# Kernel optimization log

Hardware: AMD Instinct MI355X
Metric: run time of the kernel (lower is better)

Reference implementation:

```python
"""Hybrid bidirectional encoder trunk, interleaving gated linear attention (GLA) layers
and multi-head latent attention (MLA) layers, each wrapped by a macaron pair of
half-step SwiGLU FFNs with adaLN shift/scale/gate conditioning.

Inputs:
  x_prompt (BATCH, SEQ, D_MODEL), x_sample (DEC_BATCH, DEC_SEQ, D_MODEL)
  c_prompt (BATCH, D_MODEL), c_sample (DEC_BATCH, D_MODEL)
  shared weights (see setup_inputs)
Outputs: (y_prompt (BATCH, SEQ, D_MODEL), y_sample (DEC_BATCH, DEC_SEQ, D_MODEL))
"""
import jax, jax.numpy as jnp
from jax import lax

D_MODEL = 1024
BATCH = 16
SEQ = 4096
DEPTH = 4
DEC_BATCH = 4
DEC_SEQ = 8192

N_MIXERS = 2
N_GLA_LAYERS = (DEPTH + N_MIXERS - 1) // N_MIXERS
N_MLA_LAYERS = DEPTH // N_MIXERS
D_FF = 2816
RES_HALF = 0.5
N_MOD = 9
EPS = 1e-6
GLA_HEADS = 4
GLA_DK = D_MODEL // 2 // GLA_HEADS
GLA_DV = D_MODEL // GLA_HEADS
GLA_GATE_RANK = 16
GLA_TAU = 16.0
GLA_CHUNK = 64
GLA_QK = GLA_HEADS * GLA_DK
GLA_VR = GLA_HEADS * GLA_DV
GLA_IN = 2 * GLA_QK + 2 * GLA_VR + 2 * GLA_GATE_RANK
MLA_HEADS = 8
MLA_NOPE = 128
MLA_ROPE = 64
MLA_V = 128
MLA_Q_RANK = 256
MLA_KV_RANK = 128
MLA_IN = MLA_Q_RANK + MLA_KV_RANK + MLA_ROPE
ROPE_THETA = 10000.0
Q_BLOCK = 128


def rms_norm(x, g):
    xf = x.astype(jnp.float32)
    y = xf * lax.rsqrt(jnp.mean(xf * xf, axis=-1, keepdims=True) + EPS)
    return (y * g.astype(jnp.float32)).astype(x.dtype)


def modulate(h, shift, scale):
    return h * (1 + scale[:, None, :]) + shift[:, None, :]


def swiglu_ffn(h, w_gate, w_up, w_down):
    return (jax.nn.silu(h @ w_gate) * (h @ w_up)) @ w_down


def gla_chunked(q, k, v, log_a):
    '''One-direction chunked gated linear attention.
    q, k, log_a: (B,H,S,dk) float32; v: (B,H,S,dv) float32 -> (B,H,S,dv).
    o_i = q_i^T sum_{j<=i} diag(prod_{m=j+1..i} a_m) k_j v_j^T'''
    B, H, S, dk = q.shape
    dv = v.shape[-1]
    n = S // GLA_CHUNK

    def chunks(t):
        return t.reshape(B, H, n, GLA_CHUNK, t.shape[-1])

    q, k, v, log_a = chunks(q), chunks(k), chunks(v), chunks(log_a)
    b = lax.cumsum(log_a, axis=3)
    b_last = b[:, :, :, -1:, :]
    q_in = q * jnp.exp(b)
    k_in = k * jnp.exp(-b)
    k_out = k * jnp.exp(b_last - b)
    lower_tri = jnp.tril(jnp.ones((GLA_CHUNK, GLA_CHUNK), dtype=bool))
    a = jnp.einsum('bhnid,bhnjd->bhnij', q_in, k_in)
    a = jnp.where(lower_tri, a, 0.0)
    o_intra = jnp.einsum('bhnij,bhnjv->bhniv', a, v)

    def step(state, inp):
        q_c, k_c, v_c, decay = inp
        o_c = jnp.einsum('bhid,bhdv->bhiv', q_c, state)
        state = state * decay[..., None] + jnp.einsum('bhjd,bhjv->bhdv', k_c, v_c)
        return state, o_c

    decay = jnp.exp(b_last[:, :, :, 0, :])
    xs = (jnp.moveaxis(q_in, 2, 0), jnp.moveaxis(k_out, 2, 0),
          jnp.moveaxis(v, 2, 0), jnp.moveaxis(decay, 2, 0))
    state0 = jnp.zeros((B, H, dk, dv), jnp.float32)
    _, o_inter = lax.scan(step, state0, xs)
    o = o_intra + jnp.moveaxis(o_inter, 0, 2)
    return o.reshape(B, H, S, dv)


def gla_mixer(h, w_in, w_gate_up, b_gate, g_norm, w_out):
    '''Bidirectional GLA: shared q/k/v/output-gate, separate forward/backward decay gates.'''
    B, S, _ = h.shape
    proj = h @ w_in
    cuts = [GLA_QK, 2 * GLA_QK, 2 * GLA_QK + GLA_VR, 2 * GLA_QK + 2 * GLA_VR,
            2 * GLA_QK + 2 * GLA_VR + GLA_GATE_RANK]
    q, k, v, r, a_fwd, a_bwd = jnp.split(proj, cuts, axis=-1)

    def heads(t, d):
        return t.reshape(B, S, GLA_HEADS, d).transpose(0, 2, 1, 3).astype(jnp.float32)

    q = heads(q, GLA_DK) * (GLA_DK ** -0.5)
    k = heads(k, GLA_DK)
    v = heads(v, GLA_DV)

    def log_gate(a_low, w_up, b):
        logits = (a_low @ w_up + b).astype(jnp.float32)
        return heads(jax.nn.log_sigmoid(logits) / GLA_TAU, GLA_DK)

    la_fwd = log_gate(a_fwd, w_gate_up[0], b_gate[0])
    la_bwd = log_gate(a_bwd, w_gate_up[1], b_gate[1])
    o_fwd = gla_chunked(q, k, v, la_fwd)
    flip = lambda t: jnp.flip(t, axis=2)
    o_bwd = flip(gla_chunked(flip(q), flip(k), flip(v), flip(la_bwd)))
    o = (o_fwd + o_bwd).transpose(0, 2, 1, 3)
    o = rms_norm(o, g_norm).reshape(B, S, GLA_VR).astype(h.dtype)
    return (jax.nn.silu(r) * o) @ w_out


def rope_tables(S):
    inv = 1.0 / (ROPE_THETA ** (jnp.arange(0, MLA_ROPE, 2, dtype=jnp.float32) / MLA_ROPE))
    ang = jnp.arange(S, dtype=jnp.float32)[:, None] * inv[None, :]
    return jnp.cos(ang)[:, None, :], jnp.sin(ang)[:, None, :]


def apply_rope(x, cos, sin):
    half = MLA_ROPE // 2
    x1, x2 = x[..., :half], x[..., half:]
    out = jnp.concatenate([x1 * cos - x2 * sin, x1 * sin + x2 * cos], axis=-1)
    return out.astype(x.dtype)


def mla_mixer(h, w_in, g_q, g_kv, w_uq, w_ukv, w_out):
    '''Multi-head latent attention: low-rank q and kv latents, decoupled shared rotary key,
    dense bidirectional softmax attention swept over 128-query blocks.'''
    B, S, _ = h.shape
    c_q, c_kv, k_rope = jnp.split(h @ w_in, [MLA_Q_RANK, MLA_Q_RANK + MLA_KV_RANK], axis=-1)
    c_q = rms_norm(c_q, g_q)
    c_kv = rms_norm(c_kv, g_kv)
    q = (c_q @ w_uq).reshape(B, S, MLA_HEADS, MLA_NOPE + MLA_ROPE)
    q_nope, q_rope = q[..., :MLA_NOPE], q[..., MLA_NOPE:]
    kv = (c_kv @ w_ukv).reshape(B, S, MLA_HEADS, MLA_NOPE + MLA_V)
    k_nope, v = kv[..., :MLA_NOPE], kv[..., MLA_NOPE:]
    cos, sin = rope_tables(S)
    q_rope = apply_rope(q_rope, cos, sin)
    k_rope = apply_rope(k_rope[:, :, None, :], cos, sin)[:, :, 0, :]
    scale = (MLA_NOPE + MLA_ROPE) ** -0.5
    nb = S // Q_BLOCK

    def blocks(t):
        return jnp.moveaxis(t.reshape(B, nb, Q_BLOCK, MLA_HEADS, t.shape[-1]), 1, 0)

    def attend(qs):
        qn, qr = qs
        s = (jnp.einsum('bqhd,bkhd->bhqk', qn, k_nope, preferred_element_type=jnp.float32)
             + jnp.einsum('bqhr,bkr->bhqk', qr, k_rope, preferred_element_type=jnp.float32)) * scale
        p = jax.nn.softmax(s, axis=-1).astype(v.dtype)
        return jnp.einsum('bhqk,bkhd->bqhd', p, v)

    o = lax.map(attend, (blocks(q_nope), blocks(q_rope)))
    o = jnp.moveaxis(o, 0, 1).reshape(B, S, MLA_HEADS * MLA_V)
    return o @ w_out


def trunk(x, c, ada_w, ada_b, norm_g, ffn_w_gate, ffn_w_up, ffn_w_down,
          gla_w_in, gla_w_gate_up, gla_b_gate, gla_g_norm, gla_w_out,
          mla_w_in, mla_g_q, mla_g_kv, mla_w_uq, mla_w_ukv, mla_w_out,
          final_ada_w, final_ada_b, final_g):
    c_act = jax.nn.silu(c)
    for i in range(DEPTH):
        mod = c_act @ ada_w[i] + ada_b[i]
        s1, sc1, g1, sm, scm, gm, s2, sc2, g2 = jnp.split(mod, N_MOD, axis=-1)
        h = modulate(rms_norm(x, norm_g[i, 0]), s1, sc1)
        x = x + RES_HALF * g1[:, None, :] * swiglu_ffn(h, ffn_w_gate[i, 0], ffn_w_up[i, 0], ffn_w_down[i, 0])
        h = modulate(rms_norm(x, norm_g[i, 1]), sm, scm)
        j = i // N_MIXERS
        if i % N_MIXERS == 0:
            y = gla_mixer(h, gla_w_in[j], gla_w_gate_up[j], gla_b_gate[j], gla_g_norm[j], gla_w_out[j])
        else:
            y = mla_mixer(h, mla_w_in[j], mla_g_q[j], mla_g_kv[j], mla_w_uq[j], mla_w_ukv[j], mla_w_out[j])
        x = x + gm[:, None, :] * y
        h = modulate(rms_norm(x, norm_g[i, 2]), s2, sc2)
        x = x + RES_HALF * g2[:, None, :] * swiglu_ffn(h, ffn_w_gate[i, 1], ffn_w_up[i, 1], ffn_w_down[i, 1])
    fin_shift, fin_scale = jnp.split(c_act @ final_ada_w + final_ada_b, 2, axis=-1)
    return modulate(rms_norm(x, final_g), fin_shift, fin_scale)


def setup_inputs(seed: int = 0) -> dict:
    key = jax.random.key(seed)
    ks = jax.random.split(key, 24)
    f32 = jnp.float32

    def w(k, shape, fan_in):
        return jax.random.normal(k, shape, f32) * (fan_in ** -0.5)

    def gain(k, shape):
        return 1.0 + 0.02 * jax.random.normal(k, shape, f32)

    def bias(k, shape):
        return 0.02 * jax.random.normal(k, shape, f32)

    D = D_MODEL
    return {
        'x_prompt': jax.random.normal(ks[0], (BATCH, SEQ, D), f32),
        'x_sample': jax.random.normal(ks[1], (DEC_BATCH, DEC_SEQ, D), f32),
        'c_prompt': jax.random.normal(ks[2], (BATCH, D), f32),
        'c_sample': jax.random.normal(ks[3], (DEC_BATCH, D), f32),
        'ada_w': w(ks[4], (DEPTH, D, N_MOD * D), D),
        'ada_b': bias(ks[5], (DEPTH, N_MOD * D)),
        'norm_g': gain(ks[6], (DEPTH, 3, D)),
        'ffn_w_gate': w(ks[7], (DEPTH, 2, D, D_FF), D),
        'ffn_w_up': w(ks[8], (DEPTH, 2, D, D_FF), D),
        'ffn_w_down': w(ks[9], (DEPTH, 2, D_FF, D), D_FF),
        'gla_w_in': w(ks[10], (N_GLA_LAYERS, D, GLA_IN), D),
        'gla_w_gate_up': w(ks[11], (N_GLA_LAYERS, 2, GLA_GATE_RANK, GLA_QK), GLA_GATE_RANK),
        'gla_b_gate': bias(ks[12], (N_GLA_LAYERS, 2, GLA_QK)),
        'gla_g_norm': gain(ks[13], (N_GLA_LAYERS, GLA_DV)),
        'gla_w_out': w(ks[14], (N_GLA_LAYERS, GLA_VR, D), GLA_VR),
        'mla_w_in': w(ks[15], (N_MLA_LAYERS, D, MLA_IN), D),
        'mla_g_q': gain(ks[16], (N_MLA_LAYERS, MLA_Q_RANK)),
        'mla_g_kv': gain(ks[17], (N_MLA_LAYERS, MLA_KV_RANK)),
        'mla_w_uq': w(ks[18], (N_MLA_LAYERS, MLA_Q_RANK, MLA_HEADS * (MLA_NOPE + MLA_ROPE)), MLA_Q_RANK),
        'mla_w_ukv': w(ks[19], (N_MLA_LAYERS, MLA_KV_RANK, MLA_HEADS * (MLA_NOPE + MLA_V)), MLA_KV_RANK),
        'mla_w_out': w(ks[20], (N_MLA_LAYERS, MLA_HEADS * MLA_V, D), MLA_HEADS * MLA_V),
        'final_ada_w': w(ks[21], (D, 2 * D), D),
        'final_ada_b': bias(ks[22], (2 * D,)),
        'final_g': gain(ks[23], (D,)),
    }


def reference(x_prompt, x_sample, c_prompt, c_sample, ada_w, ada_b, norm_g,
              ffn_w_gate, ffn_w_up, ffn_w_down,
              gla_w_in, gla_w_gate_up, gla_b_gate, gla_g_norm, gla_w_out,
              mla_w_in, mla_g_q, mla_g_kv, mla_w_uq, mla_w_ukv, mla_w_out,
              final_ada_w, final_ada_b, final_g):
    y_prompt = trunk(x_prompt, c_prompt, ada_w, ada_b, norm_g, ffn_w_gate, ffn_w_up, ffn_w_down,
                     gla_w_in, gla_w_gate_up, gla_b_gate, gla_g_norm, gla_w_out,
                     mla_w_in, mla_g_q, mla_g_kv, mla_w_uq, mla_w_ukv, mla_w_out,
                     final_ada_w, final_ada_b, final_g)
    y_sample = trunk(x_sample, c_sample, ada_w, ada_b, norm_g, ffn_w_gate, ffn_w_up, ffn_w_down,
                     gla_w_in, gla_w_gate_up, gla_b_gate, gla_g_norm, gla_w_out,
                     mla_w_in, mla_g_q, mla_g_kv, mla_w_uq, mla_w_ukv, mla_w_out,
                     final_ada_w, final_ada_b, final_g)
    return (y_prompt, y_sample)
```

## Files before the change

kernel.hip:

```cpp
#include <hip/hip_runtime.h>
#include <hip/hip_cooperative_groups.h>
#include <cstdio>
#include <cstdint>
namespace cg = cooperative_groups;

#define LAS __attribute__((address_space(3)))
typedef unsigned short bf16_t;
typedef short bf16x8 __attribute__((ext_vector_type(8)));
typedef short s16x4 __attribute__((ext_vector_type(4)));
typedef float f32x4 __attribute__((ext_vector_type(4)));
typedef float f32x2 __attribute__((ext_vector_type(2)));
typedef float f32x16 __attribute__((ext_vector_type(16)));
typedef unsigned u32x4 __attribute__((ext_vector_type(4)));
typedef unsigned u32x2 __attribute__((ext_vector_type(2)));

constexpr int T_ALL = 98304, TG = 49152, DM = 1024, DFF = 2816, NSEQ = 20, MODW = 9216;
constexpr float EPS = 1e-6f;
constexpr size_t XP_ELEMS = 16ull * 4096 * 1024;

constexpr size_t SZ_GU = 5632ull * 1024, SZ_DN = 1024ull * 2816, W_FFN_STRIDE = SZ_GU + SZ_DN, W_FFN_TOTAL = 8 * W_FFN_STRIDE;
constexpr size_t SZ_GIN = 3328ull * 1024, SZ_GOUT = 1024ull * 1024, SZ_MIN = 512ull * 1024, SZ_UQ = 1536ull * 256, SZ_UKV = 2048ull * 256, SZ_MOUT = 1024ull * 1024;
constexpr size_t W_MIX_STRIDE = SZ_GIN + SZ_GOUT + SZ_MIN + SZ_UQ + SZ_UKV + SZ_MOUT;
constexpr size_t W_TOTAL = W_FFN_TOTAL + 2 * W_MIX_STRIDE;
constexpr size_t OFF_W = 0;
// ... 100 lines not shown
    PG8_WAIT_V(4); PG8_BAR;
    PG8_STAGE(PG8_SB(1, 0), cB + kstep, voffB); PG8_STAGE(PG8_SA(1, 0), cA + kstep, voffA); PG8_STAGE(PG8_SB(1, 1), cB + hstepB + kstep, voffB);
    PG8_WAIT_V(6); PG8_BAR;
    for (;;) {
        const bool has_next = S.next(ui + 1, nxt);
        const char* nA = has_next ? (const char*)g.A + (size_t)nxt.pm * tstepA : cA; const char* nB = has_next ? (const char*)g.Bt + (size_t)nxt.pn * tstepB : cB;
#pragma unroll 1
        for (int t = 0; t < nt; t += 2) {
            const bool last = (t == nt - 2);
            const char* a1 = cA + (size_t)(t + 1) * kstep;
            const char* a2 = last ? nA : cA + (size_t)(t + 2) * kstep; const char* b2 = last ? nB : cB + (size_t)(t + 2) * kstep;
            const char* a3 = a2 + kstep; const char* b3 = b2 + kstep;
            PG8_LDB(B0, 0, 0); PG8_SCHED; PG8_LDA(At, 0, 0); PG8_STAGE(PG8_SA(1, 1), a1 + hstepA, voffA);
            PG8_WAIT_L(8); PG8_BAR; PG8_WAIT_L(0); PG8_MMA(0, 0, At, B0); PG8_BAR; PG8_SCHED;
            PG8_LDB(B1, 0, 1); PG8_STAGE(PG8_SB(0, 0), b2, voffB);
            PG8_BAR; PG8_WAIT_L(0); PG8_MMA(0, 1, At, B1); PG8_BAR;
            PG8_LDA(At, 0, 1); PG8_STAGE(PG8_SA(0, 0), a2, voffA);
            PG8_BAR; PG8_WAIT_L(0); PG8_MMA(1, 0, At, B0); PG8_BAR; PG8_SCHED;
            PG8_STAGE(PG8_SB(0, 1), b2 + hstepB, voffB);
            PG8_WAIT_V(6); PG8_BAR; PG8_MMA(1, 1, At, B1); PG8_BAR;
            PG8_LDB(B0, 1, 0); PG8_SCHED; PG8_LDA(At, 1, 0); PG8_STAGE(PG8_SA(0, 1), a2 + hstepA, voffA);
            PG8_WAIT_L(8); PG8_BAR; PG8_WAIT_L(0); PG8_MMA(0, 0, At, B0); PG8_BAR; PG8_SCHED;
            PG8_LDB(B1, 1, 1); PG8_STAGE(PG8_SB(1, 0), b3, voffB);
            PG8_BAR; PG8_WAIT_L(0); PG8_MMA(0, 1, At, B1); PG8_BAR;
            PG8_LDA(At, 1, 1); PG8_STAGE(PG8_SA(1, 0), a3, voffA);
            PG8_BAR; PG8_WAIT_L(0); PG8_MMA(1, 0, At, B0); PG8_BAR; PG8_SCHED;
            PG8_STAGE(PG8_SB(1, 1), b3 + hstepB, voffB);
            PG8_WAIT_V(6); PG8_BAR; PG8_MMA(1, 1, At, B1); PG8_BAR;
        }
        E(acc, cur, wr, wc, fr, fq);
        if (!has_next) break;
#pragma unroll
        for (int a = 0; a < 2; ++a)
#pragma unroll
            for (int b = 0; b < 2; ++b)
#pragma unroll
                for (int m = 0; m < 4; ++m)
#pragma unroll
                    for (int n = 0; n < 2; ++n) acc[a][b][m][n] = (f32x4){0.f, 0.f, 0.f, 0.f};
        cur = nxt; cA = nA; cB = nB; ++ui;
    }
    PG8_WAIT_V(0);
    if (wr == 0) PG8_BAR;
    PG8_BAR;
#undef PG8_SA
#undef PG8_SB
#undef PG8_STAGE
#undef PG8_LDA
#undef PG8_LDB
#undef PG8_MMA
#undef PG8_WAIT_V
#undef PG8_WAIT_L
#undef PG8_BAR
#undef PG8_SCHED
}

__device__ __forceinline__ void rows_rstd(const float* ssq, int row0, int fq, float (&rsv)[8]) {
    f32x4 q[8];
#pragma unroll
    for (int r = 0; r < 8; ++r) q[r] = *(const f32x4*)(ssq + (size_t)(row0 + (r >> 2) * 128 + (r & 3) * 16) * 16 + 4 * fq);
#pragma unroll
    for (int r = 0; r < 8; ++r) { float a = (q[r][0] + q[r][1]) + (q[r][2] + q[r][3]); a += swz_xor<16>(a); a = sum_xor32(a); rsv[r] = rsqrtf(a * (1.0f / 1024.0f) + EPS); }
}
struct EpiGateUp {
    static constexpr bool PERM = false;
    bf16_t* O; const float* ssq; const float* tb;
    __device__ __forceinline__ void operator()(const f32x4 (&acc)[2][2][4][2], const Unit& u, int wr, int wc, int fr, int fq) const {
        const int row0 = u.pm * BM + wr * 64 + fr, col = u.pn * 128 + wc * 32 + fq * 8;
        const int b = tok_batch(u.pm * 256);
        const float* tbp = tb + (size_t)b * 5632 + u.pn * BM + wc * 32 + 4 * fq;
        const f32x4 tg0 = *(const f32x4*)(tbp), tu0 = *(const f32x4*)(tbp + 16), tg1 = *(const f32x4*)(tbp + HALF), tu1 = *(const f32x4*)(tbp + HALF + 16);
        float rsv[8]; rows_rstd(ssq, row0, fq, rsv);
#pragma unroll
        for (int ai = 0; ai < 2; ++ai)
#pragma unroll
            for (int m = 0; m < 4; ++m) {
                const int row = row0 + ai * HALF + m * 16;
                const float rs = rsv[ai * 4 + m];
                bf16_t* dst = O + (size_t)row * DFF + col;
                const f32x4 g0 = acc[ai][0][m][0] * rs + tg0, u0 = acc[ai][0][m][1] * rs + tu0, g1 = acc[ai][1][m][0] * rs + tg1, u1 = acc[ai][1][m][1] * rs + tu1;
                u32x4 w;
                w.x = cvt_pk_bf16(silu_f(g0[0]) * u0[0], silu_f(g0[1]) * u0[1]); w.y = cvt_pk_bf16(silu_f(g0[2]) * u0[2], silu_f(g0[3]) * u0[3]);
                w.z = cvt_pk_bf16(silu_f(g1[0]) * u1[0], silu_f(g1[1]) * u1[1]); w.w = cvt_pk_bf16(silu_f(g1[2]) * u1[2], silu_f(g1[3]) * u1[3]);
                asm volatile("global_store_dwordx4 %0, %1, off sc1\n\ts_nop 2" :: "v"(dst), "v"(w) : "memory");
            }
    }
};
__device__ __forceinline__ f32x4 safe_rcp4(f32x4 v) { f32x4 r; for (int e = 0; e < 4; ++e) r[e] = v[e] != 0.f ? 1.0f / v[e] : 0.f; return r; }
struct EpiResid {
    static constexpr bool PERM = false;
    const float* gate; float coef; int tile0;
    bf16_t* XS; const float* gprev; const float* scprev; const float* gnext; const float* scnext; float* ssq;
    __device__ __forceinline__ void operator()(f32x4 (&acc)[2][2][4][2], const Unit& u, int wr, int wc, int fr, int fq) const {
        int upm = u.pm, upn = u.pn; float cf = coef;
        typedef __attribute__((address_space(1))) float gf32; typedef __attribute__((address_space(1))) bf16_t gbf16;
        typedef __attribute__((address_space(1))) f32x4 gf32x4; typedef __attribute__((address_space(1))) u32x2 gu32x2;
        gbf16* XSp = (gbf16*)XS; gf32* sqp = (gf32*)ssq; const gf32* gtp = (const gf32*)gate; const gf32* gnp = (const gf32*)gnext; const gf32* scp = (const gf32*)scnext;
        const gf32* gpp = (const gf32*)gprev; const gf32* spp = (const gf32*)scprev;
        asm volatile("" : "+s"(upm), "+s"(upn), "+v"(cf), "+s"(XSp), "+s"(sqp), "+s"(gtp), "+s"(gnp), "+s"(scp), "+s"(gpp), "+s"(spp));
        const int row0 = upm * BM + wr * 64 + fr, col0 = upn * BM + wc * 32 + 4 * fq;
        const int b = tok_batch((tile0 + upm) * 256);
        f32x4 t0[2][2], t1[2][2], t2[2][2], inv[2][2], cs[2][2]; u32x2 xr[3][2][2];
#pragma unroll
        for (int bj = 0; bj < 2; ++bj)
#pragma unroll
            for (int n = 0; n < 2; ++n) { t0[bj][n] = *(const gf32x4*)(gtp + (size_t)b * MODW + col0 + bj * HALF + n * 16);
                t1[bj][n] = *(const gf32x4*)(gpp + col0 + bj * HALF + n * 16);
                t2[bj][n] = *(const gf32x4*)(spp + (size_t)b * MODW + col0 + bj * HALF + n * 16); }
#pragma unroll
        for (int q = 0; q < 2; ++q)
#pragma unroll
            for (int bj = 0; bj < 2; ++bj)
#pragma unroll
                for (int n = 0; n < 2; ++n) xr[q][bj][n] = *(const gu32x2*)(XSp + (size_t)(row0 + q * 16) * DM + col0 + bj * HALF + n * 16);
        __builtin_amdgcn_sched_barrier(0);
#pragma unroll
        for (int bj = 0; bj < 2; ++bj)
#pragma unroll
            for (int n = 0; n < 2; ++n) { const f32x4 g = t0[bj][n] * cf; inv[bj][n] = safe_rcp4(t1[bj][n] * (t2[bj][n] + 1.0f));
#pragma unroll
                for (int ai = 0; ai < 2; ++ai)
#pragma unroll
                    for (int m = 0; m < 4; ++m) acc[ai][bj][m][n] = acc[ai][bj][m][n] * g; }
        __builtin_amdgcn_sched_barrier(0);
#pragma unroll
        for (int bj = 0; bj < 2; ++bj)
#pragma unroll
            for (int n = 0; n < 2; ++n) { t0[bj][n] = *(const gf32x4*)(gnp + col0 + bj * HALF + n * 16); t1[bj][n] = *(const gf32x4*)(scp + (size_t)b * MODW + col0 + bj * HALF + n * 16); }
        __builtin_amdgcn_sched_barrier(0);
#pragma unroll
        for (int bj = 0; bj < 2; ++bj)
#pragma unroll
            for (int n = 0; n < 2; ++n) cs[bj][n] = t0[bj][n] * (t1[bj][n] + 1.0f);
#pragma unroll
        for (int r = 0; r < 8; ++r) {
            const int ai = r >> 2, m = r & 3;
            const int row = row0 + ai * HALF + m * 16; float ss = 0.f;
            if (r + 2 < 8) { const int rown = row0 + ((r + 2) >> 2) * HALF + ((r + 2) & 3) * 16;
#pragma unroll
                for (int bj = 0; bj < 2; ++bj)
#pragma unroll
                    for (int n = 0; n < 2; ++n) xr[(r + 2) % 3][bj][n] = *(const gu32x2*)(XSp + (size_t)rown * DM + col0 + bj * HALF + n * 16); }
#pragma unroll
            for (int bj = 0; bj < 2; ++bj)
#pragma unroll
                for (int n = 0; n < 2; ++n) { const u32x2 xo = xr[r % 3][bj][n];
                    const f32x4 xn = (f32x4){lo_bf(xo.x), hi_bf(xo.x), lo_bf(xo.y), hi_bf(xo.y)} * inv[bj][n] + acc[ai][bj][m][n];
                    ss += (xn[0] * xn[0] + xn[1] * xn[1]) + (xn[2] * xn[2] + xn[3] * xn[3]); const f32x4 y = xn * cs[bj][n];
                    u32x2 w; w.x = cvt_pk_bf16(y[0], y[1]); w.y = cvt_pk_bf16(y[2], y[3]); *(gu32x2*)(XSp + (size_t)row * DM + col0 + bj * HALF + n * 16) = w; }
            ss += swz_xor<16>(ss); ss = sum_xor32(ss); sqp[(size_t)row * 16 + upn * 4 + wc] = ss;
            __builtin_amdgcn_sched_barrier(0);
        }
    }
};
struct EpiResidLast {
    static constexpr bool PERM = false;
    const bf16_t* XS; const float* gprev; const float* scprev; const float* gate; float coef; float* lo; float* hi_;
    __device__ __forceinline__ void operator()(f32x4 (&acc)[2][2][4][2], const Unit& u, int wr, int wc, int fr, int fq) const {
        const int row0 = u.pm * BM + wr * 64 + fr, col0 = u.pn * BM + wc * 32 + 4 * fq;
        const int b = tok_batch(u.pm * 256);
        float* dst = (u.pm * BM < T_ALL / 2) ? lo : hi_;
        f32x4 gv[2][2], inv[2][2];
#pragma unroll
        for (int bj = 0; bj < 2; ++bj)
#pragma unroll
            for (int n = 0; n < 2; ++n) { gv[bj][n] = *(const f32x4*)(gate + (size_t)b * MODW + col0 + bj * HALF + n * 16) * coef;
                inv[bj][n] = safe_rcp4(*(const f32x4*)(gprev + col0 + bj * HALF + n * 16) * (*(const f32x4*)(scprev + (size_t)b * MODW + col0 + bj * HALF + n * 16) + 1.0f)); }
// ... 358 lines not shown
#pragma unroll
    for (int r = 0; r < 16; ++r) p0[r] = __builtin_amdgcn_exp2f(p0[r]);
}
__device__ __forceinline__ void finishSM(f32x16& p0, f32x16& p1, float alpha, float& l_reg, bf16x8& pa0, bf16x8& pa1, bf16x8& pa2, bf16x8& pa3) {
#pragma unroll
    for (int r = 0; r < 16; ++r) p1[r] = __builtin_amdgcn_exp2f(p1[r]);
    float ps = 0;
#pragma unroll
    for (int r = 0; r < 16; ++r) ps += p0[r];
#pragma unroll
    for (int r = 0; r < 16; ++r) ps += p1[r];
    { auto rr = __builtin_amdgcn_permlane32_swap(__float_as_uint(ps), __float_as_uint(ps), false, false);
      ps = __uint_as_float(rr[0]) + __uint_as_float(rr[1]); }
    l_reg = l_reg * alpha + ps;
#define PK4(P, BASE, OUT) do { unsigned a0 = cvt_pk_bf16(P[BASE + 0], P[BASE + 1]), a1 = cvt_pk_bf16(P[BASE + 2], P[BASE + 3]);   \
    unsigned b0 = cvt_pk_bf16(P[BASE + 4], P[BASE + 5]), b1 = cvt_pk_bf16(P[BASE + 6], P[BASE + 7]);                              \
    auto r0 = __builtin_amdgcn_permlane32_swap(a0, b0, false, false); auto r1 = __builtin_amdgcn_permlane32_swap(a1, b1, false, false); \
    u32x4 w = {r0[0], r1[0], r0[1], r1[1]}; OUT = *reinterpret_cast<bf16x8*>(&w); } while (0)
    PK4(p0, 0, pa0); PK4(p0, 8, pa1); PK4(p1, 0, pa2); PK4(p1, 8, pa3);
#undef PK4
}
__device__ __forceinline__ void qkt(f32x16& p0, f32x16& p1, const char* Ks, const bf16x8* qr, int r32, int hi) {
    p0 = f32x16{}; p1 = f32x16{};
#pragma unroll
    for (int d0 = 0; d0 < 12; ++d0) { const int cb = (d0 * 16 + hi * 8) * 2;
        const bf16x8 b0 = *reinterpret_cast<const bf16x8*>(Ks + KSWZ(r32, cb));
        const bf16x8 b1 = *reinterpret_cast<const bf16x8*>(Ks + KSWZ(32 + r32, cb));
        p0 = __builtin_amdgcn_mfma_f32_32x32x16_bf16(b0, qr[d0], p0, 0, 0, 0);
        p1 = __builtin_amdgcn_mfma_f32_32x32x16_bf16(b1, qr[d0], p1, 0, 0, 0); }
}
__device__ __forceinline__ int v_st(int k, int c) { const int kk = (k & ~0xC) | ((k & 4) << 1) | ((k & 8) >> 1); return ((kk >> 3) * 4 + (c >> 5)) * 512 + ((kk & 7) * 32 + (c & 31)) * 2; }
__device__ __forceinline__ int v_rd_base(int lane) { return ((lane & 3) << 3) | (((lane >> 2) & 3) << 6) | (((lane >> 4) & 1) << 5) | (((lane >> 5) & 1) << 8); }
constexpr int v_rd_off(int d0, int ks, int half) { return d0 * 512 + ks * 4096 + half * 2048; }
template <int OFF> __device__ __forceinline__ s16x4 tr_read(int vb) {
    s16x4 r; asm volatile("ds_read_b64_tr_b16 %0, %1 offset:%2" : "=&v"(r) : "v"(vb), "i"(OFF) : "memory"); return r;
}
template <int D0> __device__ __forceinline__ void pv_one(f32x16& od, int vb, bf16x8 pa0, bf16x8 pa1, bf16x8 pa2, bf16x8 pa3) {
    const s16x4 l0 = tr_read<v_rd_off(D0, 0, 0)>(vb), h0 = tr_read<v_rd_off(D0, 0, 1)>(vb), l1 = tr_read<v_rd_off(D0, 1, 0)>(vb), h1 = tr_read<v_rd_off(D0, 1, 1)>(vb);
    const s16x4 l2 = tr_read<v_rd_off(D0, 2, 0)>(vb), h2 = tr_read<v_rd_off(D0, 2, 1)>(vb), l3 = tr_read<v_rd_off(D0, 3, 0)>(vb), h3 = tr_read<v_rd_off(D0, 3, 1)>(vb);
    asm volatile("s_waitcnt lgkmcnt(0)" ::: "memory"); SBAR();
#define PK(L, H) (bf16x8){L[0], L[1], L[2], L[3], H[0], H[1], H[2], H[3]}
    od = __builtin_amdgcn_mfma_f32_32x32x16_bf16(PK(l0, h0), pa0, od, 0, 0, 0);
    od = __builtin_amdgcn_mfma_f32_32x32x16_bf16(PK(l1, h1), pa1, od, 0, 0, 0);
    od = __builtin_amdgcn_mfma_f32_32x32x16_bf16(PK(l2, h2), pa2, od, 0, 0, 0);
    od = __builtin_amdgcn_mfma_f32_32x32x16_bf16(PK(l3, h3), pa3, od, 0, 0, 0);
#undef PK
}
__device__ __forceinline__ void pv_d0(f32x16* o, int vb, bf16x8 pa0, bf16x8 pa1, bf16x8 pa2, bf16x8 pa3) {
    pv_one<0>(o[0], vb, pa0, pa1, pa2, pa3); pv_one<1>(o[1], vb, pa0, pa1, pa2, pa3); pv_one<2>(o[2], vb, pa0, pa1, pa2, pa3); pv_one<3>(o[3], vb, pa0, pa1, pa2, pa3);
}

__device__ __forceinline__ void body(const bf16_t* __restrict__ Qb, const bf16_t* __restrict__ Kn, const bf16_t* __restrict__ Kr, const bf16_t* __restrict__ Vh,
                                     bf16_t* __restrict__ Ob, int seq, int pos0, const f32x2* __restrict__ rope, char* lds, LAS unsigned char* ldsl) {
    const int tid = opaque_tid(), wid = tid >> 6, lane = tid & 63, r32 = lane & 31, hi = lane >> 5;
    char* V_lds = lds; char* K_lds = lds + 3 * SHM_V;
    float* ws = (float*)(lds + 3 * SHM_V + 3 * SHM_K) + wid * 64; float* li_l = ws; float* al_l = ws + 32;
    float m_reg = -1e30f, l_reg = 0; f32x16 o[4] = {}; bf16x8 qr[12];
    const bf16_t* Qw = Qb + (size_t)(wid * QBLK + r32) * LDQ + hi * 8;
#pragma unroll
    for (int d0 = 0; d0 < 12; ++d0) qr[d0] = *reinterpret_cast<const bf16x8*>(Qw + d0 * 16);
    {
        const f32x2* rp = rope + (size_t)(pos0 + wid * QBLK + r32) * 32;
#pragma unroll
        for (int dd = 0; dd < 2; ++dd) {
            bf16x8 x1 = qr[8 + dd], x2 = qr[10 + dd];
#pragma unroll
            for (int e = 0; e < 8; ++e) {
                const f32x2 cs = rp[dd * 16 + hi * 8 + e];
                const float a = bf2f((bf16_t)x1[e]), b = bf2f((bf16_t)x2[e]);
                x1[e] = (short)f2bf(a * cs[0] - b * cs[1]); x2[e] = (short)f2bf(a * cs[1] + b * cs[0]);
            }
            qr[8 + dd] = x1; qr[10 + dd] = x2;
        }
    }
    const int vb0 = (int)(uintptr_t)V_lds + v_rd_base(lane);
    const unsigned wbase = (unsigned)__builtin_amdgcn_readfirstlane(wid) * 1024u;
    const bf16_t* ksrc[3]; int kstr[3]; const bf16_t* vsrc[2];
#pragma unroll
    for (int pc = 0; pc < 3; ++pc) { const int bb = pc * 8192 + tid * 16, row = bb / 384, cB = (bb % 384) ^ ((((row >> 1) & 7)) << 4);
        if (cB < 256) { ksrc[pc] = Kn + (size_t)row * LDK + (cB >> 1); kstr[pc] = LDK; } else { ksrc[pc] = Kr + (size_t)row * LDKR + ((cB - 256) >> 1); kstr[pc] = LDKR; } }
#pragma unroll
    for (int pc = 0; pc < 2; ++pc) { const int bb = pc * 8192 + tid * 16, sub = bb >> 9, within = (bb & 511) >> 1, kk = (sub >> 2) * 8 + (within >> 5), c = (sub & 3) * 32 + (within & 31);
        const int k = (kk & ~0xC) | ((kk & 4) << 1) | ((kk & 8) >> 1); vsrc[pc] = Vh + (size_t)k * LDK + c; }
#define KVDMA(b, k0) do { _Pragma("unroll") for (int _p = 0; _p < 3; ++_p) __builtin_amdgcn_global_load_lds((const unsigned*)(ksrc[_p] + (size_t)(k0) * kstr[_p]), \
        (LAS unsigned*)(ldsl + 3 * SHM_V + (b) * SHM_K + _p * 8192 + wbase), 16, 0, 0); \
    _Pragma("unroll") for (int _p = 0; _p < 2; ++_p) __builtin_amdgcn_global_load_lds((const unsigned*)(vsrc[_p] + (size_t)(k0) * LDK), \
        (LAS unsigned*)(ldsl + (b) * SHM_V + _p * 8192 + wbase), 16, 0, 0); } while (0)
#define RESC(a) do { if (__any((a) < 1.f)) { \
    _Pragma("unroll") for (int d = 0; d < 4; ++d) _Pragma("unroll") for (int r = 0; r < 16; ++r) o[d][r] *= (a); } } while (0)
    f32x16 pA0, pA1, pB0, pB1; float mnA, mnB, alA, alB; bf16x8 pa0, pa1, pa2, pa3; const int NT = seq / KVBLK;
    KVDMA(0, 0); KVDMA(1, KVBLK); asm volatile("s_waitcnt vmcnt(0)" ::: "memory"); __syncthreads();
    qkt(pA0, pA1, K_lds, qr, r32, hi); partialSM(pA0, pA1, m_reg, mnA, alA);
    int bp = 0, bc = 1, bn = 2;
    for (int j = 1; j + 1 < NT; j += 2) {
        KVDMA(bn, (j + 1) * KVBLK);
        SBAR(); qkt(pB0, pB1, K_lds + bc * SHM_K, qr, r32, hi);
        finishSM(pA0, pA1, alA, l_reg, pa0, pa1, pa2, pa3); SBAR();
        pv_d0(o, vb0 + bp * SHM_V, pa0, pa1, pa2, pa3); partialSM(pB0, pB1, m_reg, mnB, alB);
        RESC(alB);
        asm volatile("s_waitcnt vmcnt(0)" ::: "memory"); __syncthreads();
        { const int t = bp; bp = bc; bc = bn; bn = t; }
        if (j + 2 < NT) KVDMA(bn, (j + 2) * KVBLK);
        SBAR(); qkt(pA0, pA1, K_lds + bc * SHM_K, qr, r32, hi);
        finishSM(pB0, pB1, alB, l_reg, pa0, pa1, pa2, pa3); SBAR();
        pv_d0(o, vb0 + bp * SHM_V, pa0, pa1, pa2, pa3); partialSM(pA0, pA1, m_reg, mnA, alA);
        RESC(alA);
        asm volatile("s_waitcnt vmcnt(0)" ::: "memory"); __syncthreads();
        { const int t = bp; bp = bc; bc = bn; bn = t; }
    }
    SBAR(); qkt(pB0, pB1, K_lds + bc * SHM_K, qr, r32, hi);
    finishSM(pA0, pA1, alA, l_reg, pa0, pa1, pa2, pa3); SBAR();
    pv_d0(o, vb0 + bp * SHM_V, pa0, pa1, pa2, pa3); partialSM(pB0, pB1, m_reg, mnB, alB);
    RESC(alB);
    finishSM(pB0, pB1, alB, l_reg, pa0, pa1, pa2, pa3); SBAR();
    pv_d0(o, vb0 + bc * SHM_V, pa0, pa1, pa2, pa3);
    {
        const float rl = __builtin_amdgcn_rcpf(l_reg);
        bf16_t* Ow = Ob + (size_t)(wid * QBLK + r32) * LDO + 4 * hi;
#pragma unroll
        for (int d0 = 0; d0 < 4; ++d0)
#pragma unroll
            for (int g = 0; g < 4; ++g) { u32x2 w; w.x = cvt_pk_bf16(o[d0][4 * g] * rl, o[d0][4 * g + 1] * rl); w.y = cvt_pk_bf16(o[d0][4 * g + 2] * rl, o[d0][4 * g + 3] * rl);
                *(u32x2*)(Ow + d0 * 32 + 8 * g) = w; }
    }
#undef KVDMA
#undef RESC
}
}


namespace gla {
#define KSWZ0(row, colB) ((row) * 256 + ((colB) ^ (((row) & 7) << 4)))
constexpr int L_Q = 0, L_K = 16384, L_V = 32768, L_B = 49152, L_ST = 81920, L_TOT = 114688, L_DEC = 115712;
#define GPK(L, H) (bf16x8){L[0], L[1], L[2], L[3], H[0], H[1], H[2], H[3]}
#define LDS_BARRIER() do { asm volatile("s_waitcnt lgkmcnt(0)" ::: "memory"); __builtin_amdgcn_s_barrier(); asm volatile("" ::: "memory"); } while (0)
__device__ __forceinline__ void phase(const Params& p, int j, int grp, unsigned char* shm) {
    using att::crow; using att::v_st; using att::v_rd_base; using att::v_rd_off; using att::tr_read;
    char* lds = (char*)shm;
    const bf16_t* proj = (const bf16_t*)(p.ws + OFF_ACT + GLA_PROJ);
    bf16_t* of = (bf16_t*)(p.ws + OFF_ACT + GLA_OF);
    bf16_t* ob = (bf16_t*)(p.ws + OFF_ACT + GLA_OB);
    const float* wup_all = p.in[11] + (size_t)j * 2 * 16 * 512;
    const float* bg_all = p.in[12] + (size_t)j * 2 * 512;
    const int tid = opaque_tid(), wid = __builtin_amdgcn_readfirstlane(tid >> 6), lane = tid & 63, r32 = lane & 31, hi = lane >> 5;
    const int ib = wid & 1, wq = wid >> 1;
    const int sr = tid >> 4, sc = (tid & 15) * 8, vst0 = v_st(sr, sc), vst1 = v_st(32 + sr, sc);
    float* tot = (float*)(lds + L_TOT); float* decay = (float*)(lds + L_DEC); float* Bt = (float*)(lds + L_B);
    const int nseq = grp == 0 ? 12 : 8, items = nseq * 16;
    for (int it = opaque_bid(); it < items; it += gridDim.x) {
        const int sl = (nseq - 1) - it / 16, rem = it % 16, h = rem >> 2, dir = (rem >> 1) & 1, dvh = rem & 1;
        int start, len;
        if (grp == 0 || sl < 4) { start = sl * 4096; len = 4096; } else { start = 16384 + (sl - 4) * 8192; len = 8192; }
        const int dcol = 32 * wq + r32;
        bf16x8 wf;
#pragma unroll
        for (int e = 0; e < 8; ++e) wf[e] = (short)f2bf(wup_all[(size_t)(dir * 16 + 8 * hi + e) * 512 + h * 128 + dcol]);
        const float bias_d = bg_all[dir * 512 + h * 128 + dcol];
        for (int i = tid; i < 2048; i += 512) *(u32x4*)(lds + L_ST + i * 16) = (u32x4){0u, 0u, 0u, 0u};
        f32x16 S0 = {}, S1 = {};
        bf16_t* odst = (dir ? ob : of) + h * 256 + dvh * 128;
        const bf16_t* qsrc = proj + h * 128 + sc;
        const bf16_t* ksrc = proj + 512 + h * 128 + sc;
        const bf16_t* vsrc = proj + 1024 + h * 256 + dvh * 128 + sc;
        const bf16_t* asrc = proj + 3072 + dir * 16 + 8 * hi;
        bf16x8 rq0, rq1, rk0, rk1, rv0, rv1, ra;
#define GLA_TOK(step) (start + (dir ? (len - 1 - (step)) : (step)))
#define GLA_LOAD(c) do { const size_t ta = (size_t)GLA_TOK((c) * 64 + sr) * 3328, tb = (size_t)GLA_TOK((c) * 64 + 32 + sr) * 3328; \
        rq0 = *(const bf16x8*)(qsrc + ta); rq1 = *(const bf16x8*)(qsrc + tb); rk0 = *(const bf16x8*)(ksrc + ta); rk1 = *(const bf16x8*)(ksrc + tb); \
        rv0 = *(const bf16x8*)(vsrc + ta); rv1 = *(const bf16x8*)(vsrc + tb); ra = *(const bf16x8*)(asrc + (size_t)GLA_TOK((c) * 64 + 32 * ib + r32) * 3328); } while (0)
        GLA_LOAD(0);
        __syncthreads();
        const int nch = len / 64;
        for (int c = 0; c < nch; ++c) {
            *(bf16x8*)(lds + L_V + vst0) = rv0; *(bf16x8*)(lds + L_V + vst1) = rv1;
            const bf16x8 cq0 = rq0, cq1 = rq1, ck0 = rk0, ck1 = rk1, af = ra;
            if (c + 1 < nch) GLA_LOAD(c + 1);
            {
                f32x16 z;
#pragma unroll
                for (int r = 0; r < 16; ++r) z[r] = bias_d;
                z = __builtin_amdgcn_mfma_f32_32x32x16_bf16(af, wf, z, 0, 0, 0);
                float la[16], tg[4], ug[4];
#pragma unroll
                for (int r = 0; r < 16; ++r) { const float zz = z[r] * 1.4426950408889634f;
                    la[r] = (fminf(zz, 0.f) - __builtin_amdgcn_logf(1.0f + __builtin_amdgcn_exp2f(-fabsf(zz)))) * 0.0625f; }
#pragma unroll
                for (int g = 0; g < 4; ++g) { tg[g] = (la[4 * g] + la[4 * g + 1]) + (la[4 * g + 2] + la[4 * g + 3]); ug[g] = get_xor32(tg[g], hi); }
                float run0 = 0.f;
#pragma unroll
                for (int g = 0; g < 4; ++g) {
                    float run = run0 + (hi ? ug[g] : 0.f);
#pragma unroll
                    for (int e = 0; e < 4; ++e) { run += la[4 * g + e]; Bt[(32 * ib + 8 * g + 4 * hi + e) * 128 + dcol] = run; }
                    run0 += tg[g] + ug[g];
                }
                if (hi == 0) tot[ib * 128 + dcol] = run0;
            }
            LDS_BARRIER();
            {
                const f32x4 t0a = *(const f32x4*)(tot + sc), t0b = *(const f32x4*)(tot + sc + 4);
                const f32x4 b0a = *(const f32x4*)(Bt + sr * 128 + sc), b0b = *(const f32x4*)(Bt + sr * 128 + sc + 4);
                const f32x4 b1a = *(const f32x4*)(Bt + (32 + sr) * 128 + sc) + t0a, b1b = *(const f32x4*)(Bt + (32 + sr) * 128 + sc + 4) + t0b;
                if (tid < 128) decay[tid] = __builtin_amdgcn_exp2f(tot[tid] + tot[128 + tid]);
                u32x4 qo0, ko0, qo1, ko1;
#define GLA_CVT(QO, KO, CQ, CK, BA, BB) do { const u32x4 _q = *reinterpret_cast<const u32x4*>(&CQ), _k = *reinterpret_cast<const u32x4*>(&CK); \
        _Pragma("unroll") for (int _w = 0; _w < 4; ++_w) { const float _b0 = _w < 2 ? BA[2 * _w] : BB[2 * _w - 4], _b1 = _w < 2 ? BA[2 * _w + 1] : BB[2 * _w - 3]; \
            const float _e0 = __builtin_amdgcn_exp2f(_b0), _e1 = __builtin_amdgcn_exp2f(_b1), _n0 = __builtin_amdgcn_exp2f(-_b0), _n1 = __builtin_amdgcn_exp2f(-_b1); \
            QO[_w] = cvt_pk_bf16(lo_bf(_q[_w]) * 0.08838834764831845f * _e0, hi_bf(_q[_w]) * 0.08838834764831845f * _e1); \
// ... 302 lines not shown
```

Before: 25.06 ms.

## Split K/V DMA in MLA attention to prefetch K two blocks ahead

The MLA flash-attention loop now issues separate K and V global-to-LDS loads. K is prefetched two blocks ahead into the freed buffer and V one block ahead, and the wait is a partial vmcnt(5) instead of a full drain. This is meant to hide K load latency behind the QK^T and PV compute while the code still waits only on the data needed next. Separately, the SwiGLU epilogue's inline-asm store with an sc1 cache hint and s_nop is replaced by a plain vector store. The buffer-rotation logic is subtle, and a miscounted vmcnt could cause a data race.

```diff
diff --git a/kernel.hip b/kernel.hip
--- a/kernel.hip
+++ b/kernel.hip
@@ -206,7 +206,7 @@
                 u32x4 w;
                 w.x = cvt_pk_bf16(silu_f(g0[0]) * u0[0], silu_f(g0[1]) * u0[1]); w.y = cvt_pk_bf16(silu_f(g0[2]) * u0[2], silu_f(g0[3]) * u0[3]);
                 w.z = cvt_pk_bf16(silu_f(g1[0]) * u1[0], silu_f(g1[1]) * u1[1]); w.w = cvt_pk_bf16(silu_f(g1[2]) * u1[2], silu_f(g1[3]) * u1[3]);
-                asm volatile("global_store_dwordx4 %0, %1, off sc1\n\ts_nop 2" :: "v"(dst), "v"(w) : "memory");
+                *(u32x4*)dst = w;
             }
     }
 };
@@ -731,31 +731,39 @@
 #pragma unroll
     for (int pc = 0; pc < 2; ++pc) { const int bb = pc * 8192 + tid * 16, sub = bb >> 9, within = (bb & 511) >> 1, kk = (sub >> 2) * 8 + (within >> 5), c = (sub & 3) * 32 + (within & 31);
         const int k = (kk & ~0xC) | ((kk & 4) << 1) | ((kk & 8) >> 1); vsrc[pc] = Vh + (size_t)k * LDK + c; }
-#define KVDMA(b, k0) do { _Pragma("unroll") for (int _p = 0; _p < 3; ++_p) __builtin_amdgcn_global_load_lds((const unsigned*)(ksrc[_p] + (size_t)(k0) * kstr[_p]), \
-        (LAS unsigned*)(ldsl + 3 * SHM_V + (b) * SHM_K + _p * 8192 + wbase), 16, 0, 0); \
-    _Pragma("unroll") for (int _p = 0; _p < 2; ++_p) __builtin_amdgcn_global_load_lds((const unsigned*)(vsrc[_p] + (size_t)(k0) * LDK), \
+#define KDMA(b, k0) do { _Pragma("unroll") for (int _p = 0; _p < 3; ++_p) __builtin_amdgcn_global_load_lds((const unsigned*)(ksrc[_p] + (size_t)(k0) * kstr[_p]), \
+        (LAS unsigned*)(ldsl + 3 * SHM_V + (b) * SHM_K + _p * 8192 + wbase), 16, 0, 0); } while (0)
+#define VDMA(b, k0) do { _Pragma("unroll") for (int _p = 0; _p < 2; ++_p) __builtin_amdgcn_global_load_lds((const unsigned*)(vsrc[_p] + (size_t)(k0) * LDK), \
         (LAS unsigned*)(ldsl + (b) * SHM_V + _p * 8192 + wbase), 16, 0, 0); } while (0)
+#define ABAR() do { asm volatile("s_waitcnt lgkmcnt(0)" ::: "memory"); __builtin_amdgcn_s_barrier(); asm volatile("" ::: "memory"); } while (0)
+#define AWAIT(full) do { if (full) asm volatile("s_waitcnt vmcnt(5)" ::: "memory"); else asm volatile("s_waitcnt vmcnt(0)" ::: "memory"); } while (0)
 #define RESC(a) do { if (__any((a) < 1.f)) { \
     _Pragma("unroll") for (int d = 0; d < 4; ++d) _Pragma("unroll") for (int r = 0; r < 16; ++r) o[d][r] *= (a); } } while (0)
     f32x16 pA0, pA1, pB0, pB1; float mnA, mnB, alA, alB; bf16x8 pa0, pa1, pa2, pa3; const int NT = seq / KVBLK;
-    KVDMA(0, 0); KVDMA(1, KVBLK); asm volatile("s_waitcnt vmcnt(0)" ::: "memory"); __syncthreads();
+    KDMA(0, 0); VDMA(0, 0); KDMA(1, KVBLK); KDMA(2, 2 * KVBLK); VDMA(1, KVBLK);
+    asm volatile("s_waitcnt vmcnt(5)" ::: "memory"); ABAR();
     qkt(pA0, pA1, K_lds, qr, r32, hi); partialSM(pA0, pA1, m_reg, mnA, alA);
+    ABAR();
     int bp = 0, bc = 1, bn = 2;
     for (int j = 1; j + 1 < NT; j += 2) {
-        KVDMA(bn, (j + 1) * KVBLK);
-        SBAR(); qkt(pB0, pB1, K_lds + bc * SHM_K, qr, r32, hi);
-        finishSM(pA0, pA1, alA, l_reg, pa0, pa1, pa2, pa3); SBAR();
-        pv_d0(o, vb0 + bp * SHM_V, pa0, pa1, pa2, pa3); partialSM(pB0, pB1, m_reg, mnB, alB);
-        RESC(alB);
-        asm volatile("s_waitcnt vmcnt(0)" ::: "memory"); __syncthreads();
-        { const int t = bp; bp = bc; bc = bn; bn = t; }
-        if (j + 2 < NT) KVDMA(bn, (j + 2) * KVBLK);
-        SBAR(); qkt(pA0, pA1, K_lds + bc * SHM_K, qr, r32, hi);
-        finishSM(pB0, pB1, alB, l_reg, pa0, pa1, pa2, pa3); SBAR();
-        pv_d0(o, vb0 + bp * SHM_V, pa0, pa1, pa2, pa3); partialSM(pA0, pA1, m_reg, mnA, alA);
-        RESC(alA);
-        asm volatile("s_waitcnt vmcnt(0)" ::: "memory"); __syncthreads();
-        { const int t = bp; bp = bc; bc = bn; bn = t; }
+        { const bool k2 = j + 2 < NT;
+          if (k2) KDMA(bp, (j + 2) * KVBLK);
+          VDMA(bn, (j + 1) * KVBLK);
+          SBAR(); qkt(pB0, pB1, K_lds + bc * SHM_K, qr, r32, hi);
+          finishSM(pA0, pA1, alA, l_reg, pa0, pa1, pa2, pa3); SBAR();
+          pv_d0(o, vb0 + bp * SHM_V, pa0, pa1, pa2, pa3); partialSM(pB0, pB1, m_reg, mnB, alB);
+          RESC(alB);
+          AWAIT(k2); ABAR();
+          const int t = bp; bp = bc; bc = bn; bn = t; }
+        { const int jj = j + 1; const bool k2 = jj + 2 < NT;
+          if (k2) KDMA(bp, (jj + 2) * KVBLK);
+          VDMA(bn, (jj + 1) * KVBLK);
+          SBAR(); qkt(pA0, pA1, K_lds + bc * SHM_K, qr, r32, hi);
+          finishSM(pB0, pB1, alB, l_reg, pa0, pa1, pa2, pa3); SBAR();
+          pv_d0(o, vb0 + bp * SHM_V, pa0, pa1, pa2, pa3); partialSM(pA0, pA1, m_reg, mnA, alA);
+          RESC(alA);
+          AWAIT(k2); ABAR();
+          const int t = bp; bp = bc; bc = bn; bn = t; }
     }
     SBAR(); qkt(pB0, pB1, K_lds + bc * SHM_K, qr, r32, hi);
     finishSM(pA0, pA1, alA, l_reg, pa0, pa1, pa2, pa3); SBAR();
@@ -772,7 +780,10 @@
             for (int g = 0; g < 4; ++g) { u32x2 w; w.x = cvt_pk_bf16(o[d0][4 * g] * rl, o[d0][4 * g + 1] * rl); w.y = cvt_pk_bf16(o[d0][4 * g + 2] * rl, o[d0][4 * g + 3] * rl);
                 *(u32x2*)(Ow + d0 * 32 + 8 * g) = w; }
     }
-#undef KVDMA
+#undef KDMA
+#undef VDMA
+#undef ABAR
+#undef AWAIT
 #undef RESC
 }
 }
```

Result: no change. 25.06 ms (-0.0%).
